# Kernel tuning notes

Measured on AMD Instinct MI355X. Metric: run time of the kernel, lower is better.

The kernel has to match this reference:

```python
import math
import jax
import jax.numpy as jnp
from jax import lax
import numpy as np

D_MODEL = 1024
BATCH = 2
SEQ = 8192
DEPTH = 2
DEC_BATCH = 4
DEC_SEQ = 4096

GRID_W = 64
N_MEM = 256
D_FF = 2816
HEAD_DIM = 64
BRANCH_W = 256
N_BRANCH = 5
SSM_P = 16
SSM_G = BRANCH_W // SSM_P
SSM_N = 64
SWA_HQ = 4
SWA_HKV = 2
SWA_WIN = 128
SWA_BLK = 128
T5_BUCKETS = 32
T5_MAX_DIST = 128
NA_H = 4
NA_KH = 8
NA_KW = 16
MLA_H = 4
MLA_Q_RANK = 192
MLA_KV_RANK = 128
MLA_NOPE = 64
MLA_ROPE = 32
MLA_V = 64
MLA_BLK = 128
ROPE_THETA = 10000.0
MEM_H = 4
EPS = 1e-6
NEG = -1e30
IN_WIDTHS = (BRANCH_W,
             SWA_HQ * HEAD_DIM, SWA_HKV * HEAD_DIM, SWA_HKV * HEAD_DIM,
             NA_H * HEAD_DIM, NA_H * HEAD_DIM, NA_H * HEAD_DIM,
             MLA_Q_RANK, MLA_KV_RANK, MLA_ROPE,
             MEM_H * HEAD_DIM,
             N_BRANCH * D_MODEL)
D_IN = sum(IN_WIDTHS)


F32 = jnp.float32


def _rmsnorm(x, g):
    xf = x.astype(F32)
    y = xf * lax.rsqrt(jnp.mean(xf * xf, axis=-1, keepdims=True) + EPS)
    return (y * g.astype(F32)).astype(x.dtype)


def _swiglu(x, w_gate, w_up, w_down):
    return (jax.nn.silu(x @ w_gate) * (x @ w_up)) @ w_down


def _cplx_combine(e1, e2):
    a1r, a1i, b1r, b1i = e1
    a2r, a2i, b2r, b2i = e2
    return (a2r * a1r - a2i * a1i,
            a2r * a1i + a2i * a1r,
            a2r * b1r - a2i * b1i + b2r,
            a2r * b1i + a2i * b1r + b2i)


def _s5(u, lam_re, lam_im, log_step, b_re, b_im, c_re, c_im, d_skip, w_glu):
    Bsz, S, _ = u.shape
    uf = u.astype(F32).reshape(Bsz, S, SSM_G, SSM_P)
    lr = lam_re.astype(F32)
    li = lam_im.astype(F32)
    dt = jnp.exp(log_step.astype(F32))[..., None]
    mag = jnp.exp(lr * dt)
    a_re = mag * jnp.cos(li * dt)
    a_im = mag * jnp.sin(li * dt)
    den = lr * lr + li * li
    xr = a_re - 1.0
    k_re = (xr * lr + a_im * li) / den
    k_im = (a_im * lr - xr * li) / den
    br = b_re.astype(F32)
    bi = b_im.astype(F32)
    bb_re = k_re[..., None] * br - k_im[..., None] * bi
    bb_im = k_re[..., None] * bi + k_im[..., None] * br
    cr = c_re.astype(F32)
    ci = c_im.astype(F32)
    y = d_skip.astype(F32).reshape(SSM_G, SSM_P) * uf
    for dirn, rev in ((0, False), (1, True)):
        bu_re = jnp.einsum('bsgp,gnp->bsgn', uf, bb_re[dirn])
        bu_im = jnp.einsum('bsgp,gnp->bsgn', uf, bb_im[dirn])
        ar = jnp.broadcast_to(a_re[dirn], bu_re.shape)
        ai = jnp.broadcast_to(a_im[dirn], bu_re.shape)
        _, _, st_re, st_im = lax.associative_scan(_cplx_combine, (ar, ai, bu_re, bu_im),
                                                  reverse=rev, axis=1)
        y = y + jnp.einsum('bsgn,gpn->bsgp', st_re, cr[dirn]) \
              - jnp.einsum('bsgn,gpn->bsgp', st_im, ci[dirn])
    g = jax.nn.gelu(y.reshape(Bsz, S, BRANCH_W)).astype(u.dtype)
    return g * jax.nn.sigmoid(g @ w_glu)


def _t5_bucket(rel):
    nb = T5_BUCKETS // 2
    max_exact = nb // 2
    ret = (rel > 0).astype(jnp.int32) * nb
    n = jnp.abs(rel)
    nf = jnp.maximum(n, 1).astype(F32)
    large = max_exact + (jnp.log(nf / max_exact) / math.log(T5_MAX_DIST / max_exact)
                         * (nb - max_exact)).astype(jnp.int32)
    large = jnp.minimum(large, nb - 1)
    return ret + jnp.where(n < max_exact, n, large)


def _swa(q, k, v, sink, t5_bias):
    Bsz, S, _ = q.shape
    nb = S // SWA_BLK
    rep = SWA_HQ // SWA_HKV
    qb = q.reshape(Bsz, nb, SWA_BLK, SWA_HKV, rep, HEAD_DIM)
    pad = ((0, 0), (SWA_BLK, SWA_BLK), (0, 0), (0, 0))
    kp = jnp.pad(k.reshape(Bsz, S, SWA_HKV, HEAD_DIM), pad).reshape(Bsz, nb + 2, SWA_BLK, SWA_HKV, HEAD_DIM)
    vp = jnp.pad(v.reshape(Bsz, S, SWA_HKV, HEAD_DIM), pad).reshape(Bsz, nb + 2, SWA_BLK, SWA_HKV, HEAD_DIM)
    kb = jnp.concatenate([kp[:, :-2], kp[:, 1:-1], kp[:, 2:]], axis=2)
    vb = jnp.concatenate([vp[:, :-2], vp[:, 1:-1], vp[:, 2:]], axis=2)
    logits = jnp.einsum('bnqgrd,bnkgd->bngrqk', qb, kb,
                        preferred_element_type=F32) * (HEAD_DIM ** -0.5)
    qi = jnp.arange(SWA_BLK)[:, None]
    kj = jnp.arange(3 * SWA_BLK)[None, :]
    rel = kj - SWA_BLK - qi
    bias = t5_bias.astype(F32)[_t5_bucket(rel)]
    bias = bias.transpose(2, 0, 1).reshape(SWA_HKV, rep, SWA_BLK, 3 * SWA_BLK)
    kpos = jnp.arange(nb)[:, None] * SWA_BLK + kj - SWA_BLK
    valid = (jnp.abs(rel) <= SWA_WIN)[None] & ((kpos >= 0) & (kpos < S))[:, None, :]
    logits = jnp.where(valid[None, :, None, None], logits + bias, NEG)
    sink_col = jnp.broadcast_to(sink.astype(F32).reshape(SWA_HKV, rep)[None, None, :, :, None, None],
                                logits.shape[:-1] + (1,))
    p = jax.nn.softmax(jnp.concatenate([logits, sink_col], axis=-1), axis=-1)[..., :-1]
    out = jnp.einsum('bngrqk,bnkgd->bnqgrd', p.astype(v.dtype), vb)
    return out.reshape(Bsz, S, SWA_HQ * HEAD_DIM)


def _na(q, k, v, rpb):
    Bsz, S, _ = q.shape
    rows = S // GRID_W
    kh = min(NA_KH, rows)
    kw = NA_KW
    qg = q.reshape(Bsz, rows, GRID_W, NA_H, HEAD_DIM)
    kg = k.reshape(Bsz, rows, GRID_W, NA_H, HEAD_DIM)
    vg = v.reshape(Bsz, rows, GRID_W, NA_H, HEAD_DIM)
    cols = jnp.arange(GRID_W)
    cs = jnp.clip(cols - kw // 2, 0, GRID_W - kw)
    col_idx = cs[:, None] + jnp.arange(kw)[None, :]
    dc_idx = col_idx - cols[:, None] + (NA_KW - 1)
    rpb_f = rpb.astype(F32)

    def row_fn(args):
        r, q_row = args
        rs = jnp.clip(r - kh // 2, 0, rows - kh)
        k_rows = lax.dynamic_slice_in_dim(kg, rs, kh, axis=1)
        v_rows = lax.dynamic_slice_in_dim(vg, rs, kh, axis=1)
        k_win = k_rows[:, :, col_idx]
        v_win = v_rows[:, :, col_idx]
        logits = jnp.einsum('bchd,brckhd->bhcrk', q_row, k_win,
                            preferred_element_type=F32) * (HEAD_DIM ** -0.5)
        dr_idx = rs + jnp.arange(kh) - r + (NA_KH - 1)
        bias = rpb_f[:, dr_idx[None, :, None], dc_idx[:, None, :]]
        logits = logits + bias[None]
        p = jax.nn.softmax(logits.reshape(Bsz, NA_H, GRID_W, kh * kw), axis=-1)
        p = p.reshape(Bsz, NA_H, GRID_W, kh, kw).astype(v.dtype)
        return jnp.einsum('bhcrk,brckhd->bchd', p, v_win)

    out = lax.map(row_fn, (jnp.arange(rows), qg.transpose(1, 0, 2, 3, 4)))
    return out.transpose(1, 0, 2, 3, 4).reshape(Bsz, S, NA_H * HEAD_DIM)


def _rope(x, pos):
    half = x.shape[-1] // 2
    inv = ROPE_THETA ** (-jnp.arange(half, dtype=F32) / half)
    ang = pos.astype(F32)[:, None] * inv[None, :]
    cos = jnp.cos(ang)[:, None, :]
    sin = jnp.sin(ang)[:, None, :]
    x1 = x[..., :half].astype(F32)
    x2 = x[..., half:].astype(F32)
    return jnp.concatenate([x1 * cos - x2 * sin, x1 * sin + x2 * cos], axis=-1).astype(x.dtype)


def _mla(c_q, c_kv, k_rope, q_norm, w_q_up, kv_norm, w_kv_up):
    Bsz, S, _ = c_q.shape
    dq = MLA_NOPE + MLA_ROPE
    pos = jnp.arange(S)
    q = (_rmsnorm(c_q, q_norm) @ w_q_up).reshape(Bsz, S, MLA_H, dq)
    kv = (_rmsnorm(c_kv, kv_norm) @ w_kv_up).reshape(Bsz, S, MLA_H, MLA_NOPE + MLA_V)
    q = jnp.concatenate([q[..., :MLA_NOPE], _rope(q[..., MLA_NOPE:], pos)], axis=-1)
    kr = jnp.broadcast_to(_rope(k_rope[:, :, None, :], pos), (Bsz, S, MLA_H, MLA_ROPE))
    k = jnp.concatenate([kv[..., :MLA_NOPE], kr], axis=-1)
    v = kv[..., MLA_NOPE:]
    nb = S // MLA_BLK
    qb = q.reshape(Bsz, nb, MLA_BLK, MLA_H, dq).transpose(1, 0, 2, 3, 4)

    def blk(q_blk):
        logits = jnp.einsum('bqhd,bkhd->bhqk', q_blk, k, preferred_element_type=F32) * (dq ** -0.5)
        p = jax.nn.softmax(logits, axis=-1).astype(v.dtype)
        return jnp.einsum('bhqk,bkhd->bqhd', p, v)

    out = lax.map(blk, qb)
    return out.transpose(1, 0, 2, 3, 4).reshape(Bsz, S, MLA_H * MLA_V)


def _mem_attn(q, mem, mem_norm, w_mem_kv):
    Bsz, S, _ = q.shape
    kv = _rmsnorm(mem, mem_norm) @ w_mem_kv
    k, v = jnp.split(kv, 2, axis=-1)
    k = k.reshape(Bsz, -1, MEM_H, HEAD_DIM)
    v = v.reshape(Bsz, -1, MEM_H, HEAD_DIM)
    qh = q.reshape(Bsz, S, MEM_H, HEAD_DIM)
    logits = jnp.einsum('bshd,bmhd->bhsm', qh, k, preferred_element_type=F32) * (HEAD_DIM ** -0.5)
    p = jax.nn.softmax(logits, axis=-1).astype(v.dtype)
    return jnp.einsum('bhsm,bmhd->bshd', p, v).reshape(Bsz, S, MEM_H * HEAD_DIM)


def _trunk(x, mem, w):
    Bsz, S, _ = x.shape
    offs = np.cumsum(IN_WIDTHS)[:-1].tolist()
    h = x
    for l in range(DEPTH):
        h = h + 0.5 * _swiglu(_rmsnorm(h, w['ffn1_norm'][l]), w['ffn1_w_gate'][l],
                              w['ffn1_w_up'][l], w['ffn1_w_down'][l])
        u = _rmsnorm(h, w['mix_norm'][l])
        (a_in, swa_q, swa_k, swa_v, na_q, na_k, na_v, c_q, c_kv, k_rope, mem_q,
         gate_logits) = jnp.split(u @ w['w_in'][l], offs, axis=-1)
        branches = (
            _s5(a_in, w['ssm_lam_re'][l], w['ssm_lam_im'][l], w['ssm_log_step'][l],
                w['ssm_b_re'][l], w['ssm_b_im'][l], w['ssm_c_re'][l], w['ssm_c_im'][l],
                w['ssm_d'][l], w['ssm_w_glu'][l]),
            _swa(swa_q, swa_k, swa_v, w['swa_sink'][l], w['t5_bias']),
            _na(na_q, na_k, na_v, w['na_rpb'][l]),
            _mla(c_q, c_kv, k_rope, w['mla_q_norm'][l], w['mla_w_q_up'][l],
                 w['mla_kv_norm'][l], w['mla_w_kv_up'][l]),
            _mem_attn(mem_q, mem, w['mem_norm'][l], w['mem_w_kv'][l]),
        )
        gates = jax.nn.sigmoid(gate_logits.astype(F32)).astype(h.dtype).reshape(Bsz, S, N_BRANCH, D_MODEL)
        merged = gates[:, :, 0] * (branches[0] @ w['w_branch'][l, 0])
        for n in range(1, N_BRANCH):
            merged = merged + gates[:, :, n] * (branches[n] @ w['w_branch'][l, n])
        h = h + merged @ w['w_out'][l]
        h = h + 0.5 * _swiglu(_rmsnorm(h, w['ffn2_norm'][l]), w['ffn2_w_gate'][l],
                              w['ffn2_w_up'][l], w['ffn2_w_down'][l])
    return _rmsnorm(h, w['final_norm'])
# ... rest of the reference not shown
```

## Files before the change

### kernel.hip

```cpp
#include <hip/hip_runtime.h>
#include <hip/hip_cooperative_groups.h>
#include <cstdio>
#include <cstdint>
namespace cg = cooperative_groups;

#ifndef PROBE_PH
#define PROBE_PH 99
#define PROBE_N 0
#endif
#ifndef MEGA
#define MEGA 1
#endif

typedef unsigned short bfu;
using bf16x8 = __attribute__((ext_vector_type(8))) short;
using f32x4 = __attribute__((ext_vector_type(4))) float;
using u32x4 = __attribute__((ext_vector_type(4))) unsigned;
using u32x2 = __attribute__((ext_vector_type(2))) unsigned;

constexpr int T = 32768;
constexpr int LDS_HALF = 73728;
constexpr int LDS_BYTES = 2 * LDS_HALF;
constexpr float LOG2E = 1.4426950408889634f;

constexpr size_t SZ_WGU = 5632ull * 1024 * 2;
constexpr size_t SZ_WD = 1024ull * 2816 * 2;
constexpr size_t OFF_WGU1 = 0;
constexpr size_t OFF_WD1 = OFF_WGU1 + SZ_WGU;
constexpr size_t OFF_WGU2 = OFF_WD1 + SZ_WD;
constexpr size_t OFF_WD2 = OFF_WGU2 + SZ_WGU;
constexpr size_t OFF_WINA = OFF_WD2 + SZ_WD;
constexpr size_t OFF_WING = OFF_WINA + 2304ull * 1024 * 2;
constexpr size_t OFF_WBR = OFF_WING + 5120ull * 1024 * 2;
constexpr size_t OFF_WOUT = OFF_WBR + 5ull * 1024 * 256 * 2;
constexpr size_t OFF_WMEM = OFF_WOUT + 1024ull * 1024 * 2;
constexpr size_t OFF_WGLU = OFF_WMEM + 512ull * 1024 * 2;
constexpr size_t OFF_WQUP = OFF_WGLU + 256ull * 256 * 2;
constexpr size_t OFF_WKVUP = OFF_WQUP + 384ull * 192 * 2;
constexpr size_t OFF_XN = OFF_WKVUP + 512ull * 128 * 2;
constexpr size_t OFF_RA = OFF_XN + (size_t)T * 1024 * 2;
constexpr size_t OFF_RC = OFF_RA + (size_t)T * 2176 * 2;
constexpr size_t OFF_MEMN = OFF_RC + (size_t)T * 1024 * 2;
constexpr size_t OFF_MEMKV = OFF_MEMN + 1536ull * 1024 * 2;
constexpr size_t OFF_S5E = OFF_MEMKV + 1536ull * 512 * 2;
constexpr size_t OFF_SA = OFF_S5E + 1024ull * 2048 * 8;
constexpr size_t OFF_SAP = OFF_SA + 2048 * 8;
constexpr size_t OFF_SBB = OFF_SAP + 2048 * 8;
constexpr size_t OFF_ROPE = OFF_SBB + 2048ull * 16 * 8;
constexpr size_t OFF_T5 = OFF_ROPE + 8192ull * 16 * 4 * 2;
constexpr size_t OFF_BBH = OFF_T5 + 8192;
constexpr size_t OFF_CCH = OFF_BBH + 131072;
constexpr size_t OFF_BAR = OFF_CCH + 131072;
constexpr size_t WS_END = OFF_BAR + 256;

struct Params {
  const float* in[35];
  float* out;
  unsigned char* ws;
};

__device__ __forceinline__ int get_tid() { int t = threadIdx.x & 255; asm volatile("" : "+v"(t)); return t; }
__device__ __forceinline__ int get_tid512() { int t = threadIdx.x; asm volatile("" : "+v"(t)); return t; }
__device__ __forceinline__ int vb_id() { return __builtin_amdgcn_readfirstlane((int)(threadIdx.x >> 8)); }
#define VBLK ((int)blockIdx.x * 2 + vb_id())
#define VGRID ((int)gridDim.x * 2)
typedef __bf16 hbf16x2 __attribute__((ext_vector_type(2)));
typedef float hf32x2 __attribute__((ext_vector_type(2)));
__device__ __forceinline__ unsigned pack2(float a, float b) {
  const hf32x2 v = {a, b};
  const hbf16x2 h = __builtin_convertvector(v, hbf16x2);
  return __builtin_bit_cast(unsigned, h);
}
__device__ __forceinline__ unsigned short f2bf(float f) { return (unsigned short)(pack2(f, 0.f) & 0xFFFFu); }
__device__ __forceinline__ float bf2f(unsigned short b) { return __uint_as_float(((unsigned)b) << 16); }
__device__ __forceinline__ float bflo(unsigned u) { return __uint_as_float(u << 16); }
__device__ __forceinline__ float bfhi(unsigned u) { return __uint_as_float(u & 0xFFFF0000u); }
__device__ __forceinline__ float wave_sum(float v) {
#pragma unroll
  for (int o = 32; o > 0; o >>= 1) v += __shfl_xor(v, o);
  return v;
}
__device__ __forceinline__ float sigmoidf_(float x) { return __builtin_amdgcn_rcpf(1.f + __expf(-x)); }
__device__ __forceinline__ float geluf_(float x) {
  float z = 0.7978845608028654f * (x + 0.044715f * x * x * x);
  float th = 1.f - 2.f * __builtin_amdgcn_rcpf(1.f + __expf(2.f * z));
  return 0.5f * x * (1.f + th);
}
__device__ __forceinline__ void seq_of_token(int t, int& start, int& len) {
  if (t < 16384) { start = t & ~8191; len = 8192; }
  else { start = 16384 + ((t - 16384) & ~4095); len = 4096; }
}
__device__ __forceinline__ void unpack8(const u32x4& u, float* f) {
  f[0] = bflo(u.x); f[1] = bfhi(u.x); f[2] = bflo(u.y); f[3] = bfhi(u.y);
  f[4] = bflo(u.z); f[5] = bfhi(u.z); f[6] = bflo(u.w); f[7] = bfhi(u.w);
}

template <int WN>
__device__ __forceinline__ void gemm_main(f32x4 (&acc)[4][WN], const bfu* A, int lda, const bfu* B, int ldb, int K,
                                          unsigned char* smem) {
  constexpr int BN = 32 * WN;
  constexpr int NB = BN / 32;
  constexpr int RS = (WN == 2) ? 160 : 144;
  constexpr int ASZ = 128 * RS, BSZ = BN * RS;
  const int tid = get_tid(), lane = tid & 63, wave = tid >> 6, fr = lane & 15, fq = lane >> 4, wm = wave >> 1, wn = wave & 1;
  unsigned char* As = smem;
  unsigned char* Bs = smem + 2 * ASZ;
  const int lr = tid >> 3, lc = tid & 7;
  u32x4 ra[4], rb[NB];
  const bfu* Ap = A + (size_t)lr * lda + lc * 8;
  const bfu* Bp = B + (size_t)lr * ldb + lc * 8;
  const int nk = K >> 6;
#pragma unroll
  for (int i = 0; i < 4; ++i) ra[i] = *(const u32x4*)(Ap + (size_t)i * 32 * lda);
#pragma unroll
  for (int i = 0; i < NB; ++i) rb[i] = *(const u32x4*)(Bp + (size_t)i * 32 * ldb);
  __syncthreads();
#pragma unroll
  for (int i = 0; i < 4; ++i) *(u32x4*)(As + (lr + 32 * i) * RS + lc * 16) = ra[i];
#pragma unroll
  for (int i = 0; i < NB; ++i) *(u32x4*)(Bs + (lr + 32 * i) * RS + lc * 16) = rb[i];
  __syncthreads();
  for (int kt = 0; kt < nk; ++kt) {
    const int cur = kt & 1;
    {
      const int kn = min(kt + 1, nk - 1);
      const bfu* Ap2 = Ap + kn * 64;
      const bfu* Bp2 = Bp + kn * 64;
#pragma unroll
      for (int i = 0; i < 4; ++i) ra[i] = *(const u32x4*)(Ap2 + (size_t)i * 32 * lda);
#pragma unroll
      for (int i = 0; i < NB; ++i) rb[i] = *(const u32x4*)(Bp2 + (size_t)i * 32 * ldb);
    }
    __builtin_amdgcn_sched_barrier(0);
    const unsigned char* Ac = As + cur * ASZ;
    const unsigned char* Bc = Bs + cur * BSZ;
#pragma unroll
    for (int kk = 0; kk < 2; ++kk) {
      bf16x8 af[4], bfv[WN];
#pragma unroll
      for (int mi = 0; mi < 4; ++mi) af[mi] = *(const bf16x8*)(Ac + (wm * 64 + mi * 16 + fr) * RS + kk * 64 + fq * 16);
#pragma unroll
      for (int ni = 0; ni < WN; ++ni) bfv[ni] = *(const bf16x8*)(Bc + (wn * 16 * WN + ni * 16 + fr) * RS + kk * 64 + fq * 16);
#pragma unroll
      for (int mi = 0; mi < 4; ++mi)
#pragma unroll
        for (int ni = 0; ni < WN; ++ni) acc[mi][ni] = __builtin_amdgcn_mfma_f32_16x16x32_bf16(af[mi], bfv[ni], acc[mi][ni], 0, 0, 0);
    }
    {
      unsigned char* An = As + (cur ^ 1) * ASZ;
      unsigned char* Bn = Bs + (cur ^ 1) * BSZ;
#pragma unroll
      for (int i = 0; i < 4; ++i) *(u32x4*)(An + (lr + 32 * i) * RS + lc * 16) = ra[i];
#pragma unroll
      for (int i = 0; i < NB; ++i) *(u32x4*)(Bn + (lr + 32 * i) * RS + lc * 16) = rb[i];
    }
    __syncthreads();
  }
}

template <int WN>
__device__ __forceinline__ void gemm_chain(f32x4 (&acc)[4][WN], const bfu* A, int lda, const bfu* B, int ldb, int K,
                                           unsigned char* smem, bool first, bool has_next, const bfu* nA, int nlda, const bfu* nB, int nldb) {
  constexpr int BN = 32 * WN;
  constexpr int NB = BN / 32;
  constexpr int RS = (WN == 2) ? 160 : 144;
  constexpr int ASZ = 128 * RS, BSZ = BN * RS;
  const int tid = get_tid(), lane = tid & 63, wave = tid >> 6, fr = lane & 15, fq = lane >> 4, wm = wave >> 1, wn = wave & 1;
  unsigned char* As = smem;
  unsigned char* Bs = smem + 2 * ASZ;
  const int lr = tid >> 3, lc = tid & 7;
  u32x4 ra[4], rb[NB];
  const bfu* Ap = A + (size_t)lr * lda + lc * 8;
  const bfu* Bp = B + (size_t)lr * ldb + lc * 8;
  const int nk = K >> 6;
  if (first) {
#pragma unroll
    for (int i = 0; i < 4; ++i) ra[i] = *(const u32x4*)(Ap + (size_t)i * 32 * lda);
#pragma unroll
    for (int i = 0; i < NB; ++i) rb[i] = *(const u32x4*)(Bp + (size_t)i * 32 * ldb);
// ... 334 lines not shown
    const int idx = (i * 64 + lane) * 4;
    const float4 gg = *(const float4*)(g + idx);
    float4 y;
    y.x = v[i].x * r * gg.x; y.y = v[i].y * r * gg.y; y.z = v[i].z * r * gg.z; y.w = v[i].w * r * gg.w;
    if (outb) { u32x2 o; o.x = pack2(y.x, y.y); o.y = pack2(y.z, y.w); *(u32x2*)(outb + idx) = o; }
    if (copy_f) *(float4*)(copy_f + idx) = v[i];
    if (norm_f) *(float4*)(norm_f + idx) = y;
  }
}

__device__ __forceinline__ void norm_rows_phase(const Params& p, const float* gain, int first_layer_copy, int w) {
  const int row = w * 4 + (get_tid() >> 6);
  bfu* xn = (bfu*)(p.ws + OFF_XN) + (size_t)row * 1024;
  if (first_layer_copy) {
    const float* x = (row < 16384) ? (p.in[0] + (size_t)row * 1024) : (p.in[1] + (size_t)(row - 16384) * 1024);
    rms_row(x, gain, xn, p.out + (size_t)row * 1024, nullptr);
  } else {
    rms_row(p.out + (size_t)row * 1024, gain, xn, nullptr, nullptr);
  }
}

__device__ __forceinline__ int t5_bucket(int rel) {
  const int nb = 16, max_exact = 8;
  int ret = (rel > 0) ? nb : 0;
  int n = rel < 0 ? -rel : rel;
  if (n < max_exact) return ret + n;
  int large = max_exact + (int)(log((double)n / 8.0) / log(16.0) * 8.0 + 1e-9);
  if (large > nb - 1) large = nb - 1;
  return ret + large;
}

__device__ __forceinline__ void phase_prep(const Params& p, int l, unsigned char* smem) {
  int nconv = 0;
#pragma unroll 1
  for (int i = 0; i < NCD; ++i) nconv += cd_tiles(i);
  for (int w = VBLK; w < nconv; w += VGRID) {
    int x = w;
    int i = 0;
    while (x >= cd_tiles(i)) { x -= cd_tiles(i); ++i; }
    CD d; get_cd(p, l, i, d);
    conv_tile(d, x, smem);
  }
  const int n_norm = T / 4, n_mem = 1536 / 4;
  for (int w = VBLK; w < n_norm + n_mem; w += VGRID) {
    if (w < n_norm) { norm_rows_phase(p, p.in[4] + l * 1024, l == 0, w); }
    else {
      const int row = (w - n_norm) * 4 + (get_tid() >> 6);
      const float* src = (row < 512) ? (p.in[2] + (size_t)row * 1024) : (p.in[3] + (size_t)(row - 512) * 1024);
      rms_row(src, p.in[26] + l * 1024, (bfu*)(p.ws + OFF_MEMN) + (size_t)row * 1024, nullptr, nullptr);
    }
  }
  const int n_ssm = 8;
  const int n_misc = (l == 0) ? (512 + 5) : 0;
  for (int w = VGRID - 1 - VBLK; w < n_ssm + n_misc; w += VGRID) {
    int x = w;
    if (x < n_ssm) {
      const int e = x * 256 + get_tid();
      const int d = e >> 10, g = (e >> 6) & 15;
      const int li_ = (l * 2 + d) * 16 + g;
      const double lr = p.in[10][(size_t)li_ * 64 + (e & 63)], li = p.in[11][(size_t)li_ * 64 + (e & 63)];
      const double dt = exp((double)p.in[12][li_]);
      const double mag = exp(lr * dt);
      const double are = mag * cos(li * dt), aim = mag * sin(li * dt);
      const double den = lr * lr + li * li;
      const double xr = are - 1.0;
      const double kre = (xr * lr + aim * li) / den, kim = (aim * lr - xr * li) / den;
      float2* SA = (float2*)(p.ws + OFF_SA);
      float2* SAP = (float2*)(p.ws + OFF_SAP);
      float2* SBB = (float2*)(p.ws + OFF_SBB);
      SA[e] = make_float2((float)are, (float)aim);
      const double magp = exp(lr * dt * 32.0);
      SAP[e] = make_float2((float)(magp * cos(li * dt * 32.0)), (float)(magp * sin(li * dt * 32.0)));
      const float* bre = p.in[13] + ((size_t)li_ * 64 + (e & 63)) * 16;
      const float* bim = p.in[14] + ((size_t)li_ * 64 + (e & 63)) * 16;
      bfu* BBH = (bfu*)(p.ws + OFF_BBH);
      bfu* CCH = (bfu*)(p.ws + OFF_CCH);
      const int nn = e & 63;
#pragma unroll 1
      for (int pp = 0; pp < 16; ++pp) {
        const double br = bre[pp], bi = bim[pp];
        const float vre = (float)(kre * br - kim * bi), vim = (float)(kre * bi + kim * br);
        SBB[(size_t)e * 16 + pp] = make_float2(vre, vim);
        BBH[((size_t)((d * 16 + g) * 128 + nn)) * 16 + pp] = f2bf(vre);
        BBH[((size_t)((d * 16 + g) * 128 + 64 + nn)) * 16 + pp] = f2bf(vim);
        const size_t cidx = ((size_t)(li_ * 16 + pp)) * 64 + nn;
        CCH[((size_t)((d * 16 + g) * 16 + pp)) * 128 + nn] = f2bf(p.in[15][cidx]);
        CCH[((size_t)((d * 16 + g) * 16 + pp)) * 128 + 64 + nn] = f2bf(-p.in[16][cidx]);
      }
      continue;
    }
    x -= n_ssm;
    if (x < 512) {
      const int e = x * 256 + get_tid();
      const int pos = e >> 4, i = e & 15;
      const double inv = pow(10000.0, -(double)i / 16.0);
      const double ang = (double)pos * inv;
      float* rc = (float*)(p.ws + OFF_ROPE);
      rc[e] = (float)cos(ang);
      rc[8192 * 16 + e] = (float)sin(ang);
      continue;
    }
    x -= 512;
    {
      const int e = x * 256 + get_tid();
      if (e < 4 * 257) {
        const int h = e / 257, r = e - h * 257;
// ... 28 lines not shown
    __syncthreads();
#pragma unroll
    for (int it = 0; it < 8; ++it) {
      const int cid = it * 512 + tid;
      const int r = cid >> 4, c = (cid & 15) * 8;
      *(u32x4*)(HID + (size_t)(mt * 256 + r) * 2816 + nt * 128 + c) = *(const u32x4*)(Hs + r * 136 + c);
    }
  }
}

__device__ __forceinline__ void phase_resid_gemm(const Params& p, const bfu* A, int lda, int K, const bfu* W, float alpha, unsigned char* smem) {
  const int Mt = T / 256, Nt = 4;
  FOR_TILES(id, Mt * Nt) {
    int mt, nt; tile_mn(id, Mt, Nt, mt, nt);
    f32x4 acc[8][4]; zero_acc_big(acc);
    gemm_big(acc, A + (size_t)mt * 256 * lda, lda, W + (size_t)nt * 256 * K, K, K, smem);
    const float* Cs = (const float*)smem;
#pragma unroll 1
    for (int ch = 0; ch < 2; ++ch) {
      acc_to_lds_big(acc, ch, smem);
#pragma unroll
      for (int it = 0; it < 8; ++it) {
        const int cid = it * 512 + get_tid512();
        const int r = cid >> 4, c = (cid & 15) * 8;
        float* hp = p.out + (size_t)(mt * 256 + r) * 1024 + nt * 256 + ch * 128 + c;
        float4 h0 = *(float4*)hp, h1 = *(float4*)(hp + 4);
        const float* cs = Cs + r * 132 + c;
        h0.x += alpha * cs[0]; h0.y += alpha * cs[1]; h0.z += alpha * cs[2]; h0.w += alpha * cs[3];
        h1.x += alpha * cs[4]; h1.y += alpha * cs[5]; h1.z += alpha * cs[6]; h1.w += alpha * cs[7];
        *(float4*)hp = h0; *(float4*)(hp + 4) = h1;
      }
    }
  }
}

__device__ __forceinline__ void plain_tile(const bfu* A, int lda, const bfu* W, int K, bfu* out, int ldo, unsigned char* smem) {
  f32x4 acc[4][4]; zero_acc<4>(acc);
  gemm_main<4>(acc, A, lda, W, K, K, smem);
  acc_to_lds<4>(acc, smem);
  const float* Cs = (const float*)smem;
#pragma unroll
  for (int it = 0; it < 8; ++it) {
    const int cid = it * 256 + get_tid();
    const int r = cid >> 4, c = (cid & 15) * 8;
    const float* cs = Cs + r * 132 + c;
    u32x4 st; st.x = pack2(cs[0], cs[1]); st.y = pack2(cs[2], cs[3]); st.z = pack2(cs[4], cs[5]); st.w = pack2(cs[6], cs[7]);
    *(u32x4*)(out + (size_t)r * ldo + c) = st;
  }
}

__device__ __forceinline__ void plain_big(const bfu* A, int lda, const bfu* W, int K, bfu* out, int ldo, int ncols, unsigned char* smem) {
  f32x4 acc[8][4]; zero_acc_big(acc);
  gemm_big(acc, A, lda, W, K, K, smem);
  const int tid = get_tid512(), lane = tid & 63, wave = tid >> 6, fr = lane & 15, fq = lane >> 4, wm = wave >> 2, wn = wave & 3;
  bfu* Hs = (bfu*)smem;
  __syncthreads();
#pragma unroll
  for (int mi = 0; mi < 8; ++mi)
#pragma unroll
    for (int ni = 0; ni < 4; ++ni) {
      const unsigned p01 = pack2(acc[mi][ni][0], acc[mi][ni][1]), p23 = pack2(acc[mi][ni][2], acc[mi][ni][3]);
      bfu* hp = Hs + (wm * 128 + mi * 16 + fq * 4) * 264 + wn * 64 + ni * 16 + fr;
      hp[0] = (bfu)(p01 & 0xFFFFu); hp[264] = (bfu)(p01 >> 16); hp[528] = (bfu)(p23 & 0xFFFFu); hp[792] = (bfu)(p23 >> 16);
    }
  __syncthreads();
#pragma unroll
  for (int it = 0; it < 16; ++it) {
    const int cid = it * 512 + tid;
    const int r = cid >> 5, c = (cid & 31) * 8;
    if (c < ncols) *(u32x4*)(out + (size_t)r * ldo + c) = *(const u32x4*)(Hs + r * 264 + c);
  }
}

__device__ __forceinline__ void phase_inproj(const Params& p, unsigned char* smem) {
  const bfu* XN = (const bfu*)(p.ws + OFF_XN);
  bfu* RA = (bfu*)(p.ws + OFF_RA);
  const int Mt = T / 256, Nt = 9;
  const int n1 = Mt * Nt, n2 = 6 * 2;
  FOR_TILES(id, n1 + n2) {
    if (id < n1) {
      int mt, nt; tile_mn(id, Mt, Nt, mt, nt);
      plain_big(XN + (size_t)mt * 256 * 1024, 1024, (const bfu*)(p.ws + OFF_WINA) + (size_t)nt * 256 * 1024, 1024,
                RA + (size_t)mt * 256 * 2176 + nt * 256, 2176, 2176 - nt * 256, smem);
    } else {
      const int x = id - n1; const int mt = x >> 1, nt = x & 1;
      plain_big((const bfu*)(p.ws + OFF_MEMN) + (size_t)mt * 256 * 1024, 1024, (const bfu*)(p.ws + OFF_WMEM) + (size_t)nt * 256 * 1024, 1024,
                (bfu*)(p.ws + OFF_MEMKV) + (size_t)mt * 256 * 512 + nt * 256, 512, 256, smem);
    }
  }
}

template <bool FULL>
__device__ __forceinline__ void s5_item(const Params& p, int l, int ci, unsigned char* smem) {
  const int tid = get_tid(), lane = tid & 63, wave = tid >> 6, fr = lane & 15, fq = lane >> 4;
  bfu* ub = (bfu*)smem;
  float* BU = (float*)(smem + 16384) + wave * (16 * 128);
  bfu* SB = (bfu*)(smem + 16384 + 32768) + wave * (16 * 136);
  bfu* RA = (bfu*)(p.ws + OFF_RA);
  const bfu* src = RA + (size_t)ci * 32 * 2176;
  __syncthreads();
#pragma unroll
  for (int i = 0; i < 4; ++i) {
    const int id = tid + 256 * i; const int r = id >> 5, c = id & 31;
    *(u32x4*)(ub + r * 256 + c * 8) = *(const u32x4*)(src + (size_t)r * 2176 + c * 8);
  }
  __syncthreads();
  const float2* SA = (const float2*)(p.ws + OFF_SA);
  float2* E = (float2*)(p.ws + OFF_S5E);
  const bfu* BBH = (const bfu*)(p.ws + OFF_BBH);
  const bfu* CCH = (const bfu*)(p.ws + OFF_CCH);
  const bf16x8 zero8 = {0, 0, 0, 0, 0, 0, 0, 0};
  const float* dsk = p.in[17] + l * 256;
#pragma unroll 1
  for (int gi = 0; gi < 4; ++gi) {
    const int g = wave * 4 + gi;
    f32x4 yacc[2];
    yacc[0] = f32x4{0.f, 0.f, 0.f, 0.f}; yacc[1] = f32x4{0.f, 0.f, 0.f, 0.f};
#pragma unroll 1
    for (int d = 0; d < 2; ++d) {
      const int e = d * 1024 + g * 64 + lane;
      const float2 a = SA[e];
      float xr = 0.f, xi = 0.f;
      if (FULL) { const float2 x0 = E[(size_t)ci * 2048 + e]; xr = x0.x; xi = x0.y; }
// ... 41 lines not shown
          asm volatile("s_waitcnt lgkmcnt(0)" ::: "memory");
        }
      }
      if (!FULL) E[(size_t)ci * 2048 + e] = make_float2(xr, xi);
    }
    if (FULL) {
#pragma unroll
      for (int sc = 0; sc < 2; ++sc)
#pragma unroll
        for (int j = 0; j < 4; ++j) {
          const int t = sc * 16 + fq * 4 + j, col = g * 16 + fr;
          const float v = yacc[sc][j] + dsk[col] * bf2f(ub[t * 256 + col]);
          RA[(size_t)(ci * 32 + t) * 2176 + col] = f2bf(geluf_(v));
        }
    }
  }
}

__device__ __forceinline__ void s5a_item(const Params& p, int l, int ci, unsigned char* smem) {
  const int tid = get_tid(), lane = tid & 63, wave = tid >> 6;
  bfu* ub = (bfu*)smem;
  const bfu* src = (const bfu*)(p.ws + OFF_RA) + (size_t)ci * 32 * 2176;
  __syncthreads();
#pragma unroll
  for (int i = 0; i < 4; ++i) {
    const int id = tid + 256 * i; const int r = id >> 5, c = id & 31;
    *(u32x4*)(ub + r * 256 + c * 8) = *(const u32x4*)(src + (size_t)r * 2176 + c * 8);
  }
  __syncthreads();
  const float2* SA = (const float2*)(p.ws + OFF_SA);
  const float2* SBB = (const float2*)(p.ws + OFF_SBB);
  float2* E = (float2*)(p.ws + OFF_S5E);
  for (int gi = 0; gi < 4; ++gi) {
    const int g = wave * 4 + gi;
    for (int d = 0; d < 2; ++d) {
      const int e = d * 1024 + g * 64 + lane;
      const float2 a = SA[e];
      float bbr[16], bbi[16];
#pragma unroll
      for (int q = 0; q < 8; ++q) { const f32x4 t4 = *(const f32x4*)(SBB + (size_t)e * 16 + q * 2); bbr[2 * q] = t4[0]; bbi[2 * q] = t4[1]; bbr[2 * q + 1] = t4[2]; bbi[2 * q + 1] = t4[3]; }
      float xr = 0.f, xi = 0.f;
      for (int s = 0; s < 32; ++s) {
        const int t = d ? 31 - s : s;
        const u32x4 u0 = *(const u32x4*)(ub + t * 256 + g * 16), u1 = *(const u32x4*)(ub + t * 256 + g * 16 + 8);
        float uu[16]; unpack8(u0, uu); unpack8(u1, uu + 8);
        float br = 0.f, bi = 0.f;
#pragma unroll
        for (int q = 0; q < 16; ++q) { br += bbr[q] * uu[q]; bi += bbi[q] * uu[q]; }
        const float nx = a.x * xr - a.y * xi + br, ny = a.x * xi + a.y * xr + bi;
        xr = nx; xi = ny;
      }
      E[(size_t)ci * 2048 + e] = make_float2(xr, xi);
    }
  }
}

__device__ __forceinline__ void s5b_item(const Params& p, int w) {
  const int gid = w * 256 + get_tid();
  const int seq = gid >> 11, e = gid & 2047, d = e >> 10;
  int start, len;
  if (seq < 2) { start = seq * 8192; len = 8192; } else { start = 16384 + (seq - 2) * 4096; len = 4096; }
  const int c0 = start >> 5, nc = len >> 5;
  const float2 ap = ((const float2*)(p.ws + OFF_SAP))[e];
  float2* E = (float2*)(p.ws + OFF_S5E);
  float cr = 0.f, cim = 0.f;
  for (int b = 0; b < nc; b += 16) {
    float tr[16], ti[16];
#pragma unroll
    for (int i = 0; i < 16; ++i) { const int c = d ? (nc - 1 - (b + i)) : (b + i); const float2 tt = E[(size_t)(c0 + c) * 2048 + e]; tr[i] = tt.x; ti[i] = tt.y; }
#pragma unroll
    for (int i = 0; i < 16; ++i) {
      const int c = d ? (nc - 1 - (b + i)) : (b + i);
      E[(size_t)(c0 + c) * 2048 + e] = make_float2(cr, cim);
      const float nr = ap.x * cr - ap.y * cim + tr[i], ni = ap.x * cim + ap.y * cr + ti[i];
      cr = nr; cim = ni;
    }
  }
}

__device__ __forceinline__ void s5c_item(const Params& p, int l, int ci, unsigned char* smem) {
  const int tid = get_tid(), lane = tid & 63, wave = tid >> 6;
  bfu* ub = (bfu*)smem;
  float* y = (float*)(smem + 16384);
  float* sre = (float*)(smem + 49152) + wave * (2 * 8 * 68);
  float* sim = sre + 8 * 68;
  bfu* RA = (bfu*)(p.ws + OFF_RA);
  const bfu* src = RA + (size_t)ci * 32 * 2176;
  __syncthreads();
#pragma unroll
  for (int i = 0; i < 4; ++i) {
    const int id = tid + 256 * i; const int r = id >> 5, c = id & 31;
    *(u32x4*)(ub + r * 256 + c * 8) = *(const u32x4*)(src + (size_t)r * 2176 + c * 8);
  }
#pragma unroll
  for (int i = 0; i < 32; ++i) y[tid + 256 * i] = 0.f;
  __syncthreads();
  const float2* SA = (const float2*)(p.ws + OFF_SA);
  const float2* SBB = (const float2*)(p.ws + OFF_SBB);
  const float2* E = (const float2*)(p.ws + OFF_S5E);
  const int tsub = lane >> 4, pp = lane & 15;
  for (int gi = 0; gi < 4; ++gi) {
    const int g = wave * 4 + gi;
    for (int d = 0; d < 2; ++d) {
      const int e = d * 1024 + g * 64 + lane;
      const float2 a = SA[e];
      float bbr[16], bbi[16];
// ... 479 lines not shown
      for (int k = 0; k < 8; ++k) MG_STEP()
#pragma unroll
      for (int mi = 0; mi < 4; ++mi)
#pragma unroll
        for (int nh = 0; nh < 2; ++nh) {
          const u32x4 g4 = gpl[(mi * 2 + nh) * 512];
          accO[mi][2 * nh][0] += bflo(g4.x) * acc[mi][2 * nh][0];
          accO[mi][2 * nh][1] += bfhi(g4.x) * acc[mi][2 * nh][1];
          accO[mi][2 * nh][2] += bflo(g4.y) * acc[mi][2 * nh][2];
          accO[mi][2 * nh][3] += bfhi(g4.y) * acc[mi][2 * nh][3];
          accO[mi][2 * nh + 1][0] += bflo(g4.z) * acc[mi][2 * nh + 1][0];
          accO[mi][2 * nh + 1][1] += bfhi(g4.z) * acc[mi][2 * nh + 1][1];
          accO[mi][2 * nh + 1][2] += bflo(g4.w) * acc[mi][2 * nh + 1][2];
          accO[mi][2 * nh + 1][3] += bfhi(g4.w) * acc[mi][2 * nh + 1][3];
          acc[mi][2 * nh] = f32x4{0.f, 0.f, 0.f, 0.f}; acc[mi][2 * nh + 1] = f32x4{0.f, 0.f, 0.f, 0.f};
        }
    }
#undef MG_STEP
#undef MG_ISSUE
    __syncthreads();
    float* Cs = (float*)smem;
#pragma unroll
    for (int mi = 0; mi < 4; ++mi)
#pragma unroll
      for (int ni = 0; ni < 4; ++ni)
#pragma unroll
        for (int j = 0; j < 4; ++j) Cs[(wm * 64 + mi * 16 + fq * 4 + j) * 132 + wn * 64 + ni * 16 + fr] = accO[mi][ni][j];
    __syncthreads();
#pragma unroll
    for (int it = 0; it < 8; ++it) {
      const int cid = it * 512 + tid;
      const int r = cid >> 4, c = (cid & 15) * 8;
      const float* cs = Cs + r * 132 + c;
      u32x4 st; st.x = pack2(cs[0], cs[1]); st.y = pack2(cs[2], cs[3]); st.z = pack2(cs[4], cs[5]); st.w = pack2(cs[6], cs[7]);
      *(u32x4*)(MG + (size_t)(mt * 256 + r) * 1024 + nt * 128 + c) = st;
    }
  }
}

constexpr int NPH = 14;

template <int ph>
__device__ __forceinline__ void run_phase(const Params& p, int l, unsigned char* smem_raw) {
  unsigned char* smem = smem_raw + vb_id() * LDS_HALF;
  switch (ph) {
    case 0: phase_prep(p, l, smem); break;
    case 1: phase_ffn_gu(p, 0, smem_raw); break;
    case 2: phase_resid_gemm(p, (const bfu*)(p.ws + OFF_RA), 2816, 2816, (const bfu*)(p.ws + OFF_WD1), 0.5f, smem_raw); break;
    case 3:
      for (int w = VBLK; w < T / 4; w += VGRID) norm_rows_phase(p, p.in[8] + l * 1024, 0, w);
      break;
    case 4: phase_inproj(p, smem_raw); break;
    case 5: {
      const int n1 = (T / 128) * 7, n2 = 1024;
      for (int w = VBLK; w < n1 + n2; w += VGRID) {
        if (w < n1) mla_prep_tile(p, w, smem); else s5_item<false>(p, l, w - n1, smem);
      }
    } break;
    case 6: {
      const int nmla = 1024, nb = 48, nswa = 1024, nna = 2048, nmem = 1024;
      for (int w = VBLK; w < nmla + nb + nswa + nna + nmem; w += VGRID) {
        int x = w;
        if (x < nmla) { mla_item(p, x, smem); continue; }
        x -= nmla;
        if (x < nb) { s5b_item(p, x); continue; }
        x -= nb;
        if (x < nswa) { swa_item(p, l, x, smem); continue; }
        x -= nswa;
        if (x < nna) { na_item(p, l, x, smem); continue; }
        x -= nna;
        memattn_item(p, x, smem);
      }
    } break;
    case 7: break;
    case 15:
      for (int w = VBLK; w < 1024; w += VGRID) s5_item<true>(p, l, w, smem);
      break;
    case 8:
      for (int w = VBLK; w < T / 64; w += VGRID) glu_item(p, w, smem);
      break;
    case 9: phase_merge(p, smem_raw); break;
    case 10: phase_resid_gemm(p, (const bfu*)(p.ws + OFF_RC), 1024, 1024, (const bfu*)(p.ws + OFF_WOUT), 1.0f, smem_raw); break;
    case 11:
      for (int w = VBLK; w < T / 4; w += VGRID) norm_rows_phase(p, p.in[30] + l * 1024, 0, w);
      break;
    case 12: phase_ffn_gu(p, 1, smem_raw); break;
    case 13: phase_resid_gemm(p, (const bfu*)(p.ws + OFF_RA), 2816, 2816, (const bfu*)(p.ws + OFF_WD2), 0.5f, smem_raw); break;
    default: {
      for (int w = VBLK; w < T / 4; w += VGRID) {
        const int row = w * 4 + (get_tid() >> 6);
        float* hp = p.out + (size_t)row * 1024;
        rms_row(hp, p.in[34], nullptr, nullptr, hp);
      }
    } break;
  }
}

#if MEGA
__device__ __forceinline__ void gbar(unsigned* ctr, unsigned target) {
  __syncthreads();
  if (threadIdx.x == 0) {
    __builtin_amdgcn_fence(__ATOMIC_RELEASE, "agent");
    __hip_atomic_fetch_add(ctr, 1u, __ATOMIC_RELAXED, __HIP_MEMORY_SCOPE_AGENT);
    while (__hip_atomic_load(ctr, __ATOMIC_RELAXED, __HIP_MEMORY_SCOPE_AGENT) < target) __builtin_amdgcn_s_sleep(2);
    __builtin_amdgcn_fence(__ATOMIC_ACQUIRE, "agent");
  }
  __syncthreads();
}
__global__ void __launch_bounds__(512, 2) k_mega(Params p) {
// ... 69 lines not shown
```

Measured before the change: 6.927 ms.

## Recast S5 chunk-end state scan as MFMA GEMM with precomputed decay-weighted B

Replaces the per-lane sequential 32-step complex recurrence that computes chunk-end S5 states with a bf16 MFMA GEMM. The prep phase now builds a weight matrix that folds the decay powers, discretization factor and B into one operand per direction and group. Phase 5 launches 256 GEMM tiles instead of 1024 scalar items. It also rewrites the plain_big epilogue to stage fp32 accumulators through LDS in two column halves. The new operand is stored in bf16, which lowers the precision of the SSM chunk states.

New measurement: 6.858 ms. No clear change (-1.0%).

```diff
diff --git a/kernel.hip b/kernel.hip
--- a/kernel.hip
+++ b/kernel.hip
@@ -50,7 +50,8 @@
 constexpr size_t OFF_T5 = OFF_ROPE + 8192ull * 16 * 4 * 2;
 constexpr size_t OFF_BBH = OFF_T5 + 8192;
 constexpr size_t OFF_CCH = OFF_BBH + 131072;
-constexpr size_t OFF_BAR = OFF_CCH + 131072;
+constexpr size_t OFF_WEND = OFF_CCH + 131072;
+constexpr size_t OFF_BAR = OFF_WEND + 2ull * 16 * 128 * 512 * 2;
 constexpr size_t WS_END = OFF_BAR + 256;
 
 struct Params {
@@ -125,6 +126,70 @@
     {
       const int kn = min(kt + 1, nk - 1);
       const bfu* Ap2 = Ap + kn * 64;
+      const bfu* Bp2 = Bp + kn * 64;
+#pragma unroll
+      for (int i = 0; i < 4; ++i) ra[i] = *(const u32x4*)(Ap2 + (size_t)i * 32 * lda);
+#pragma unroll
+      for (int i = 0; i < NB; ++i) rb[i] = *(const u32x4*)(Bp2 + (size_t)i * 32 * ldb);
+    }
+    __builtin_amdgcn_sched_barrier(0);
+    const unsigned char* Ac = As + cur * ASZ;
+    const unsigned char* Bc = Bs + cur * BSZ;
+#pragma unroll
+    for (int kk = 0; kk < 2; ++kk) {
+      bf16x8 af[4], bfv[WN];
+#pragma unroll
+      for (int mi = 0; mi < 4; ++mi) af[mi] = *(const bf16x8*)(Ac + (wm * 64 + mi * 16 + fr) * RS + kk * 64 + fq * 16);
+#pragma unroll
+      for (int ni = 0; ni < WN; ++ni) bfv[ni] = *(const bf16x8*)(Bc + (wn * 16 * WN + ni * 16 + fr) * RS + kk * 64 + fq * 16);
+#pragma unroll
+      for (int mi = 0; mi < 4; ++mi)
+#pragma unroll
+        for (int ni = 0; ni < WN; ++ni) acc[mi][ni] = __builtin_amdgcn_mfma_f32_16x16x32_bf16(af[mi], bfv[ni], acc[mi][ni], 0, 0, 0);
+    }
+    {
+      unsigned char* An = As + (cur ^ 1) * ASZ;
+      unsigned char* Bn = Bs + (cur ^ 1) * BSZ;
+#pragma unroll
+      for (int i = 0; i < 4; ++i) *(u32x4*)(An + (lr + 32 * i) * RS + lc * 16) = ra[i];
+#pragma unroll
+      for (int i = 0; i < NB; ++i) *(u32x4*)(Bn + (lr + 32 * i) * RS + lc * 16) = rb[i];
+    }
+    __syncthreads();
+  }
+}
+
+__device__ __forceinline__ void gemm_s5a(f32x4 (&acc)[4][4], const bfu* A, const bfu* B, int ldb, unsigned char* smem) {
+  constexpr int WN = 4;
+  constexpr int K = 512;
+  const size_t lda = (size_t)32 * 2176;
+  constexpr int BN = 32 * WN;
+  constexpr int NB = BN / 32;
+  constexpr int RS = (WN == 2) ? 160 : 144;
+  constexpr int ASZ = 128 * RS, BSZ = BN * RS;
+  const int tid = get_tid(), lane = tid & 63, wave = tid >> 6, fr = lane & 15, fq = lane >> 4, wm = wave >> 1, wn = wave & 1;
+  unsigned char* As = smem;
+  unsigned char* Bs = smem + 2 * ASZ;
+  const int lr = tid >> 3, lc = tid & 7;
+  u32x4 ra[4], rb[NB];
+  const bfu* Ap = A + (size_t)lr * lda + (lc >> 1) * 2176 + (lc & 1) * 8;
+  const bfu* Bp = B + (size_t)lr * ldb + lc * 8;
+  const int nk = K >> 6;
+#pragma unroll
+  for (int i = 0; i < 4; ++i) ra[i] = *(const u32x4*)(Ap + (size_t)i * 32 * lda);
+#pragma unroll
+  for (int i = 0; i < NB; ++i) rb[i] = *(const u32x4*)(Bp + (size_t)i * 32 * ldb);
+  __syncthreads();
+#pragma unroll
+  for (int i = 0; i < 4; ++i) *(u32x4*)(As + (lr + 32 * i) * RS + lc * 16) = ra[i];
+#pragma unroll
+  for (int i = 0; i < NB; ++i) *(u32x4*)(Bs + (lr + 32 * i) * RS + lc * 16) = rb[i];
+  __syncthreads();
+  for (int kt = 0; kt < nk; ++kt) {
+    const int cur = kt & 1;
+    {
+      const int kn = min(kt + 1, nk - 1);
+      const bfu* Ap2 = Ap + (size_t)kn * (4 * 2176);
       const bfu* Bp2 = Bp + kn * 64;
 #pragma unroll
       for (int i = 0; i < 4; ++i) ra[i] = *(const u32x4*)(Ap2 + (size_t)i * 32 * lda);
@@ -565,6 +630,38 @@
   }
   const int n_ssm = 8;
   const int n_misc = (l == 0) ? (512 + 5) : 0;
+  for (int w = VBLK; w < 256; w += VGRID) {
+    const int q = w * 256 + get_tid();
+    const int e = q >> 5, ee = q & 31;
+    const int d = e >> 10, g = (e >> 6) & 15, nn = e & 63;
+    const int li_ = (l * 2 + d) * 16 + g;
+    const double lr = p.in[10][(size_t)li_ * 64 + nn], li = p.in[11][(size_t)li_ * 64 + nn];
+    const double dt = exp((double)p.in[12][li_]);
+    const double mag = exp(lr * dt);
+    const double are = mag * cos(li * dt), aim = mag * sin(li * dt);
+    const double den = lr * lr + li * li;
+    const double xr = are - 1.0;
+    const double kre = (xr * lr + aim * li) / den, kim = (aim * lr - xr * li) / den;
+    const double magp = exp(lr * dt * ee);
+    const double pr = magp * cos(li * dt * ee), pi = magp * sin(li * dt * ee);
+    const int t = d ? ee : 31 - ee;
+    const float* bre = p.in[13] + ((size_t)li_ * 64 + nn) * 16;
+    const float* bim = p.in[14] + ((size_t)li_ * 64 + nn) * 16;
+    bfu* WE = (bfu*)(p.ws + OFF_WEND);
+    unsigned wr[8], wi[8];
+#pragma unroll
+    for (int pp = 0; pp < 16; pp += 2) {
+      const double br0 = bre[pp], bi0 = bim[pp], br1 = bre[pp + 1], bi1 = bim[pp + 1];
+      const double vre0 = kre * br0 - kim * bi0, vim0 = kre * bi0 + kim * br0;
+      const double vre1 = kre * br1 - kim * bi1, vim1 = kre * bi1 + kim * br1;
+      wr[pp >> 1] = pack2((float)(pr * vre0 - pi * vim0), (float)(pr * vre1 - pi * vim1));
+      wi[pp >> 1] = pack2((float)(pr * vim0 + pi * vre0), (float)(pr * vim1 + pi * vre1));
+    }
+    u32x4* dre = (u32x4*)(WE + ((size_t)((d * 16 + g) * 128 + nn)) * 512 + t * 16);
+    u32x4* dim = (u32x4*)(WE + ((size_t)((d * 16 + g) * 128 + 64 + nn)) * 512 + t * 16);
+    dre[0] = u32x4{wr[0], wr[1], wr[2], wr[3]}; dre[1] = u32x4{wr[4], wr[5], wr[6], wr[7]};
+    dim[0] = u32x4{wi[0], wi[1], wi[2], wi[3]}; dim[1] = u32x4{wi[4], wi[5], wi[6], wi[7]};
+  }
   for (int w = VGRID - 1 - VBLK; w < n_ssm + n_misc; w += VGRID) {
     int x = w;
     if (x < n_ssm) {
@@ -699,23 +796,20 @@
 __device__ __forceinline__ void plain_big(const bfu* A, int lda, const bfu* W, int K, bfu* out, int ldo, int ncols, unsigned char* smem) {
   f32x4 acc[8][4]; zero_acc_big(acc);
   gemm_big(acc, A, lda, W, K, K, smem);
-  const int tid = get_tid512(), lane = tid & 63, wave = tid >> 6, fr = lane & 15, fq = lane >> 4, wm = wave >> 2, wn = wave & 3;
-  bfu* Hs = (bfu*)smem;
-  __syncthreads();
-#pragma unroll
-  for (int mi = 0; mi < 8; ++mi)
-#pragma unroll
-    for (int ni = 0; ni < 4; ++ni) {
-      const unsigned p01 = pack2(acc[mi][ni][0], acc[mi][ni][1]), p23 = pack2(acc[mi][ni][2], acc[mi][ni][3]);
-      bfu* hp = Hs + (wm * 128 + mi * 16 + fq * 4) * 264 + wn * 64 + ni * 16 + fr;
-      hp[0] = (bfu)(p01 & 0xFFFFu); hp[264] = (bfu)(p01 >> 16); hp[528] = (bfu)(p23 & 0xFFFFu); hp[792] = (bfu)(p23 >> 16);
-    }
-  __syncthreads();
-#pragma unroll
-  for (int it = 0; it < 16; ++it) {
-    const int cid = it * 512 + tid;
-    const int r = cid >> 5, c = (cid & 31) * 8;
-    if (c < ncols) *(u32x4*)(out + (size_t)r * ldo + c) = *(const u32x4*)(Hs + r * 264 + c);
+  const float* Cs = (const float*)smem;
+#pragma unroll 1
+  for (int ch = 0; ch < 2; ++ch) {
+    acc_to_lds_big(acc, ch, smem);
+    if (ch * 128 < ncols) {
+#pragma unroll
+      for (int it = 0; it < 8; ++it) {
+        const int cid = it * 512 + get_tid512();
+        const int r = cid >> 4, c = (cid & 15) * 8;
+        const float* cs = Cs + r * 132 + c;
+        u32x4 st; st.x = pack2(cs[0], cs[1]); st.y = pack2(cs[2], cs[3]); st.z = pack2(cs[4], cs[5]); st.w = pack2(cs[6], cs[7]);
+        *(u32x4*)(out + (size_t)r * ldo + ch * 128 + c) = st;
+      }
+    }
   }
 }
 
@@ -863,6 +957,24 @@
       }
       E[(size_t)ci * 2048 + e] = make_float2(xr, xi);
     }
+  }
+}
+
+__device__ __forceinline__ void s5a_gemm_item(const Params& p, int x, unsigned char* smem) {
+  const int tid = get_tid();
+  const int mtile = x & 7, gd = x >> 3, g = gd >> 1, d = gd & 1;
+  const bfu* A = (const bfu*)(p.ws + OFF_RA) + (size_t)(mtile * 128) * 32 * 2176 + g * 16;
+  const bfu* B = (const bfu*)(p.ws + OFF_WEND) + (size_t)((d * 16 + g) * 128) * 512;
+  f32x4 acc[4][4]; zero_acc<4>(acc);
+  gemm_s5a(acc, A, B, 512, smem);
+  acc_to_lds<4>(acc, smem);
+  const float* Cs = (const float*)smem;
+  float2* E = (float2*)(p.ws + OFF_S5E);
+#pragma unroll 4
+  for (int it = 0; it < 32; ++it) {
+    const int cid = it * 256 + tid;
+    const int m = cid >> 6, n = cid & 63;
+    E[(size_t)(mtile * 128 + m) * 2048 + d * 1024 + g * 64 + n] = make_float2(Cs[m * 132 + n], Cs[m * 132 + 64 + n]);
   }
 }
 
@@ -1448,9 +1560,9 @@
       break;
     case 4: phase_inproj(p, smem_raw); break;
     case 5: {
-      const int n1 = (T / 128) * 7, n2 = 1024;
+      const int n1 = (T / 128) * 7, n2 = 256;
       for (int w = VBLK; w < n1 + n2; w += VGRID) {
-        if (w < n1) mla_prep_tile(p, w, smem); else s5_item<false>(p, l, w - n1, smem);
+        if (w < n1) mla_prep_tile(p, w, smem); else s5a_gemm_item(p, w - n1, smem);
       }
     } break;
     case 6: {
```
